# Optimization experiments

Measured on AMD Instinct MI355X. Metric: run time of the kernel, lower is better.

The kernel has to match this reference:

```python
"""Hybrid chunk-causal streaming-encoder block (Griffin-style parallel gated branches).

Per layer:
  u = RMSNorm(h)
  [q | k | v | u_ssm | gate_logits] = u @ W_in            (one combined input projection)
  A: chunked band attention (own chunk + 8 previous chunks, per-head clipped relative-position bias)
  B: S5 diagonal complex SSM (32 groups x 16 channels, 64-dim state per group, ZOH, associative scan),
     y = Re(C s) + D x, then GELU + GLU
  y_A = A @ W_A, y_B = B @ W_B                               (each branch to D_MODEL)
  h = h + (sigmoid(g_A) * y_A + sigmoid(g_B) * y_B) @ W_out
  h = h + relu(RMSNorm(h) @ W_1)^2 @ W_2                     (squared-ReLU MLP)
Final RMSNorm.

Input  x: (BATCH, SEQ, D_MODEL) float32; per-layer parameters carry a leading DEPTH axis.
Output:   (BATCH, SEQ, D_MODEL).
"""
import math
import jax, jax.numpy as jnp
from jax import lax

D_MODEL = 1024
BATCH = 16
SEQ = 4096
DEPTH = 1

CHUNK = 64
N_LEFT_CHUNKS = 8
BAND = N_LEFT_CHUNKS + 1
ATT_HEADS = 8
HEAD_DIM = 64
ATT_WIDTH = ATT_HEADS * HEAD_DIM
REL_CLIP = 128
SSM_WIDTH = D_MODEL // 2
SSM_GROUP = 16
SSM_GROUPS = SSM_WIDTH // SSM_GROUP
SSM_STATE = 64
N_BRANCH = 2
IN_WIDTH = 3 * ATT_WIDTH + SSM_WIDTH + N_BRANCH * D_MODEL
D_FF = 4 * D_MODEL
EPS = 1e-6
DT_MIN = 1e-3
DT_MAX = 1e-1
NEG_INF = -1e30


def rms_norm(x, g):
    xf = x.astype(jnp.float32)
    y = xf * lax.rsqrt(jnp.mean(xf * xf, axis=-1, keepdims=True) + EPS)
    return (y * g.astype(jnp.float32)).astype(x.dtype)


def chunked_band_attention(q, k, v, rel_bias):
    b, s, h, dh = q.shape
    nc = s // CHUNK
    pad = N_LEFT_CHUNKS * CHUNK
    qc = q.reshape(b, nc, CHUNK, h, dh)
    kp = jnp.pad(k, ((0, 0), (pad, 0), (0, 0), (0, 0))).reshape(b, nc + N_LEFT_CHUNKS, CHUNK, h, dh)
    vp = jnp.pad(v, ((0, 0), (pad, 0), (0, 0), (0, 0))).reshape(b, nc + N_LEFT_CHUNKS, CHUNK, h, dh)
    w = jnp.arange(BAND)
    band_idx = jnp.arange(nc)[:, None] + w[None, :]
    kb = kp[:, band_idx]
    vb = vp[:, band_idx]
    scores = jnp.einsum('bnchd,bnwjhd->bnhcwj', qc, kb).astype(jnp.float32) * (dh ** -0.5)
    c = jnp.arange(CHUNK)
    dist = (BAND - 1 - w)[None, :, None] * CHUNK + c[:, None, None] - c[None, None, :]
    bias = rel_bias.astype(jnp.float32)[:, jnp.clip(dist, -REL_CLIP, REL_CLIP) + REL_CLIP]
    valid = (jnp.arange(nc)[:, None] - N_LEFT_CHUNKS + w[None, :]) >= 0
    scores = jnp.where(valid[None, :, None, None, :, None], scores + bias[None, None], NEG_INF)
    probs = jax.nn.softmax(scores.reshape(b, nc, h, CHUNK, BAND * CHUNK), axis=-1)
    probs = probs.reshape(b, nc, h, CHUNK, BAND, CHUNK).astype(v.dtype)
    out = jnp.einsum('bnhcwj,bnwjhd->bnchd', probs, vb)
    return out.reshape(b, s, h * dh)


def s5_ssm(u, a_re, a_im, log_dt, b_re, b_im, c_re, c_im, d_skip):
    f32 = jnp.float32
    b, s, _ = u.shape
    uf = u.astype(f32).reshape(b, s, SSM_GROUPS, SSM_GROUP)
    lam = lax.complex(a_re.astype(f32), a_im.astype(f32))
    dt = jnp.exp(log_dt.astype(f32))[:, None]
    lam_bar = jnp.exp(lam * dt)
    b_bar = ((lam_bar - 1.0) / lam)[..., None] * lax.complex(b_re.astype(f32), b_im.astype(f32))
    bu = jnp.einsum('gph,bsgh->bsgp', b_bar, uf.astype(jnp.complex64))
    a_seq = jnp.broadcast_to(lam_bar, bu.shape)

    def combine(e1, e2):
        a1, x1 = e1
        a2, x2 = e2
        return a1 * a2, a2 * x1 + x2

    _, states = lax.associative_scan(combine, (a_seq, bu), axis=1)
    c_mat = lax.complex(c_re.astype(f32), c_im.astype(f32))
    y = jnp.einsum('ghp,bsgp->bsgh', c_mat, states).real + d_skip.astype(f32) * uf
    return y.reshape(b, s, SSM_WIDTH).astype(u.dtype)


def mixer_block(h, norm_g, w_in, b_gate, rel_bias, a_re, a_im, log_dt, b_re, b_im, c_re, c_im,
                d_skip, w_glu, w_proj_a, w_proj_b, w_out):
    b, s, _ = h.shape
    u = rms_norm(h, norm_g)
    z = u @ w_in
    q, k, v, us, zg = jnp.split(
        z, [ATT_WIDTH, 2 * ATT_WIDTH, 3 * ATT_WIDTH, 3 * ATT_WIDTH + SSM_WIDTH], axis=-1)
    heads = (b, s, ATT_HEADS, HEAD_DIM)
    att = chunked_band_attention(q.reshape(heads), k.reshape(heads), v.reshape(heads), rel_bias)
    y_a = att @ w_proj_a
    ys = jax.nn.gelu(s5_ssm(us, a_re, a_im, log_dt, b_re, b_im, c_re, c_im, d_skip))
    glu_v, glu_g = jnp.split(ys @ w_glu, 2, axis=-1)
    y_b = (glu_v * jax.nn.sigmoid(glu_g)) @ w_proj_b
    gates = jax.nn.sigmoid(zg + b_gate).reshape(b, s, N_BRANCH, D_MODEL)
    mixed = gates[:, :, 0] * y_a + gates[:, :, 1] * y_b
    return mixed @ w_out


def setup_inputs(seed: int = 0) -> dict:
    key = jax.random.key(seed)
    ks = jax.random.split(key, 24)
    L, G, P, Hg = DEPTH, SSM_GROUPS, SSM_STATE, SSM_GROUP
    nrm = lambda k, shape, scale: jax.random.normal(k, shape, jnp.float32) * scale
    x = jax.random.normal(ks[0], (BATCH, SEQ, D_MODEL), jnp.float32)
    norm_mix = 1.0 + nrm(ks[1], (L, D_MODEL), 0.01)
    w_in = nrm(ks[2], (L, D_MODEL, IN_WIDTH), D_MODEL ** -0.5)
    b_gate = nrm(ks[3], (L, N_BRANCH * D_MODEL), 0.01)
    rel_bias = nrm(ks[4], (L, ATT_HEADS, 2 * REL_CLIP + 1), 0.5)
    ssm_a_re = -0.5 * jnp.exp(nrm(ks[5], (L, G, P), 0.01))
    ssm_a_im = math.pi * jnp.arange(P, dtype=jnp.float32)[None, None, :] * (1.0 + nrm(ks[6], (L, G, P), 0.01))
    ssm_log_dt = jax.random.uniform(ks[7], (L, G), jnp.float32, math.log(DT_MIN), math.log(DT_MAX))
    ssm_b_re = nrm(ks[8], (L, G, P, Hg), (2.0 * Hg) ** -0.5)
    ssm_b_im = nrm(ks[9], (L, G, P, Hg), (2.0 * Hg) ** -0.5)
    ssm_c_re = nrm(ks[10], (L, G, Hg, P), (2.0 * P) ** -0.5)
    ssm_c_im = nrm(ks[11], (L, G, Hg, P), (2.0 * P) ** -0.5)
    ssm_d = nrm(ks[12], (L, G, Hg), 1.0)
    w_glu = nrm(ks[13], (L, SSM_WIDTH, 2 * SSM_WIDTH), SSM_WIDTH ** -0.5)
    w_proj_a = nrm(ks[14], (L, ATT_WIDTH, D_MODEL), ATT_WIDTH ** -0.5)
    w_proj_b = nrm(ks[15], (L, SSM_WIDTH, D_MODEL), SSM_WIDTH ** -0.5)
    w_out = nrm(ks[16], (L, D_MODEL, D_MODEL), D_MODEL ** -0.5)
    norm_ffn = 1.0 + nrm(ks[17], (L, D_MODEL), 0.01)
    w_ff1 = nrm(ks[18], (L, D_MODEL, D_FF), D_MODEL ** -0.5)
    w_ff2 = nrm(ks[19], (L, D_FF, D_MODEL), D_FF ** -0.5)
    norm_final = 1.0 + nrm(ks[20], (D_MODEL,), 0.01)
    return {'x': x, 'norm_mix': norm_mix, 'w_in': w_in, 'b_gate': b_gate, 'rel_bias': rel_bias,
            'ssm_a_re': ssm_a_re, 'ssm_a_im': ssm_a_im, 'ssm_log_dt': ssm_log_dt,
            'ssm_b_re': ssm_b_re, 'ssm_b_im': ssm_b_im, 'ssm_c_re': ssm_c_re, 'ssm_c_im': ssm_c_im,
            'ssm_d': ssm_d, 'w_glu': w_glu, 'w_proj_a': w_proj_a, 'w_proj_b': w_proj_b,
            'w_out': w_out, 'norm_ffn': norm_ffn, 'w_ff1': w_ff1, 'w_ff2': w_ff2,
            'norm_final': norm_final}


def reference(x, norm_mix, w_in, b_gate, rel_bias, ssm_a_re, ssm_a_im, ssm_log_dt,
              ssm_b_re, ssm_b_im, ssm_c_re, ssm_c_im, ssm_d, w_glu, w_proj_a, w_proj_b,
              w_out, norm_ffn, w_ff1, w_ff2, norm_final):
    h = x
    for l in range(DEPTH):
        h = h + mixer_block(h, norm_mix[l], w_in[l], b_gate[l], rel_bias[l], ssm_a_re[l], ssm_a_im[l],
                            ssm_log_dt[l], ssm_b_re[l], ssm_b_im[l], ssm_c_re[l], ssm_c_im[l],
                            ssm_d[l], w_glu[l], w_proj_a[l], w_proj_b[l], w_out[l])
        f = rms_norm(h, norm_ffn[l]) @ w_ff1[l]
        h = h + jnp.square(jax.nn.relu(f)) @ w_ff2[l]
    return rms_norm(h, norm_final)
```

## Files before the change

kernel.hip:

```cpp
#include <hip/hip_runtime.h>
#include <hip/hip_cooperative_groups.h>
#include <cstdio>
#include <cstdint>
namespace cg = cooperative_groups;
#ifndef ONE_LAUNCH
#define ONE_LAUNCH 1
#endif
#define DI __device__ __forceinline__
typedef float f32x2 __attribute__((ext_vector_type(2)));
typedef float f32x16 __attribute__((ext_vector_type(16)));
typedef unsigned u32x2 __attribute__((ext_vector_type(2)));
typedef short s16x4 __attribute__((ext_vector_type(4)));
typedef __bf16 bf2_t __attribute__((ext_vector_type(2)));
DI unsigned pkbf(float lo, float hi) { f32x2 v = {lo, hi}; return __builtin_bit_cast(unsigned, __builtin_convertvector(v, bf2_t)); }
DI float bf_lo(unsigned w) { return __uint_as_float(w << 16); }
DI float bf_hi(unsigned w) { return __uint_as_float(w & 0xffff0000u); }
DI float sigmoid_f(float x) { return __builtin_amdgcn_rcpf(1.0f + __expf(-x)); }
DI unsigned pk4u8(float a, float b, float c, float d) { return (unsigned)(a * 255.0f + 0.5f) | ((unsigned)(b * 255.0f + 0.5f) << 8) | ((unsigned)(c * 255.0f + 0.5f) << 16) | ((unsigned)(d * 255.0f + 0.5f) << 24); }
DI float u8f(unsigned w, int e) { return (float)((w >> (8 * e)) & 0xffu); }
namespace pg8 {
#define PG8_LAS __attribute__((address_space(3)))
typedef unsigned short bf16_t;
typedef short bf16x8 __attribute__((ext_vector_type(8)));
typedef float f32x4 __attribute__((ext_vector_type(4)));
// ... 306 lines not shown
constexpr int TOK = 65536, DM = 1024, SEQ = 4096, NCH = 64, NBC = 1024;
constexpr size_t MiB = 1u << 20;
constexpr size_t WS_ROWSS1 = 0, WS_ROWSS2 = 256 * 1024;
constexpr size_t WS_BAR = 512 * 1024, BAR_BYTES = 16384 + 256, WS_QCTR = WS_BAR + 14336, WS_PCNT = WS_BAR + 16384;
constexpr size_t WS_WIN = 1 * MiB, WS_WGLU = 9 * MiB, WS_WAB = 10 * MiB, WS_WOUT = 12 * MiB, WS_WFF1 = 14 * MiB, WS_WFF2 = 22 * MiB;
constexpr size_t WS_MCAT = 30 * MiB;
constexpr size_t WS_WEND = 102 * MiB;
constexpr size_t WS_SEND = 111 * MiB;
constexpr size_t WS_UC = 128 * MiB;
constexpr size_t WS_XN = 200 * MiB;
constexpr size_t WS_MIXED = 328 * MiB;
constexpr size_t WS_Q = 328 * MiB;
constexpr size_t WS_K = 392 * MiB;
constexpr size_t WS_VT = 456 * MiB;
constexpr size_t WS_GATES = 520 * MiB;
constexpr size_t WS_HB = 776 * MiB;
constexpr size_t WS_HID = 264 * MiB;
constexpr size_t WS_ATT = 904 * MiB;
constexpr size_t WS_H2B = 128 * MiB;
constexpr size_t WS_END = 968 * MiB;
constexpr int LDS_BYTES = 147456;
constexpr float LOG2E = 1.4426950408889634f;

struct Args { const float* in[21]; float* out; unsigned char* ws; int ph_lo, ph_hi; };

DI float wave_sum(float v) {
#pragma unroll
    for (int o = 1; o < 64; o <<= 1) v += __shfl_xor(v, o);
    return v;
}
DI void transpose_item(const float* W, int K, int N, bf16_t* WT, const float* sc, LAS float* scr, int k0, int n0, int sn0, int lane) {
    float wv[32];
#pragma unroll
    for (int i = 0; i < 32; ++i) wv[i] = W[(size_t)(k0 + 2 * i + (lane >> 5)) * N + sn0 + (lane & 31)];
#pragma unroll
    for (int i = 0; i < 32; ++i) { const int kk = 2 * i + (lane >> 5); float v = wv[i]; if (sc) v *= sc[k0 + kk]; scr[kk * 33 + (lane & 31)] = v; }
    asm volatile("s_waitcnt lgkmcnt(0)" ::: "memory");
    const int c = lane & 7;
#pragma unroll
    for (int j = 0; j < 4; ++j) { const int n = (lane >> 3) + 8 * j; const LAS float* s = scr + (8 * c) * 33 + n;
        u32x4 o; o.x = pkbf(s[0 * 33], s[1 * 33]); o.y = pkbf(s[2 * 33], s[3 * 33]); o.z = pkbf(s[4 * 33], s[5 * 33]); o.w = pkbf(s[6 * 33], s[7 * 33]);
        *(u32x4*)(WT + (size_t)(n0 + n) * K + k0 + 8 * c) = o; }
    asm volatile("s_waitcnt lgkmcnt(0)" ::: "memory");
}
constexpr int SL = 130;
DI void ssm_precompute(LAS unsigned char* lds, const Args& a, unsigned char* ws, int blk, int tid) {
    const int g = blk >> 2, r = blk & 3;
    LAS float* L = (LAS float*)lds; LAS float* Cc = L + 65 * SL + 2;     LAS float* Bb = Cc + 16 * SL; LAS bf16_t* KtR = (LAS bf16_t*)(Bb + 2048);
    const float *a_re = a.in[5], *a_im = a.in[6], *log_dt = a.in[7], *b_re = a.in[8], *b_im = a.in[9], *c_re = a.in[10], *c_im = a.in[11], *dsk = a.in[12];
    const double dt = exp((double)log_dt[g]);
    if (tid < 64) { const int p = tid; const double zr = (double)a_re[g * 64 + p] * dt, zi = (double)a_im[g * 64 + p] * dt;
        double s, c; sincos(zi, &s, &c); const double e = exp(zr); const double lr = e * c, li = e * s; double pr = 1.0, pi_ = 0.0;
        for (int d = 0; d < 65; ++d) { L[d * SL + p * 2] = (float)pr; L[d * SL + p * 2 + 1] = (float)pi_; const double nr = pr * lr - pi_ * li; pi_ = pr * li + pi_ * lr; pr = nr; } }
    for (int idx = tid; idx < 1024; idx += 512) { const int p = idx >> 4; const double ar = a_re[g * 64 + p], ai = a_im[g * 64 + p]; const double zr = ar * dt, zi = ai * dt;
        double s, c; sincos(zi, &s, &c); const double e = exp(zr); const double nr = e * c - 1.0, ni = e * s, den = ar * ar + ai * ai;
        const double qr = (nr * ar + ni * ai) / den, qi = (ni * ar - nr * ai) / den;
        const double br = b_re[g * 1024 + idx], bi = b_im[g * 1024 + idx];
        Bb[idx * 2] = (float)(qr * br - qi * bi); Bb[idx * 2 + 1] = (float)(qr * bi + qi * br);
        const int ch = idx >> 6, cp = idx & 63;
        Cc[ch * SL + cp * 2] = c_re[g * 1024 + idx]; Cc[ch * SL + cp * 2 + 1] = c_im[g * 1024 + idx]; }
    __syncthreads();
    {
        const int h = tid & 15, d0 = tid >> 4, d1 = d0 + 32;
        float acc0[16], acc1[16];
#pragma unroll
        for (int e = 0; e < 16; ++e) { acc0[e] = 0.f; acc1[e] = 0.f; }
        for (int p = 0; p < 64; ++p) { const f32x2 cv = *(const LAS f32x2*)(Cc + h * SL + p * 2), l0 = *(const LAS f32x2*)(L + d0 * SL + p * 2), l1 = *(const LAS f32x2*)(L + d1 * SL + p * 2);
            const float w0r = cv[0] * l0[0] - cv[1] * l0[1], w0i = cv[0] * l0[1] + cv[1] * l0[0], w1r = cv[0] * l1[0] - cv[1] * l1[1], w1i = cv[0] * l1[1] + cv[1] * l1[0];
            const LAS f32x4* bp = (const LAS f32x4*)(Bb + p * 32);
#pragma unroll
            for (int e2 = 0; e2 < 8; ++e2) { const f32x4 bb = bp[e2];
                acc0[2 * e2] += w0r * bb[0] - w0i * bb[1]; acc0[2 * e2 + 1] += w0r * bb[2] - w0i * bb[3];
                acc1[2 * e2] += w1r * bb[0] - w1i * bb[1]; acc1[2 * e2 + 1] += w1r * bb[2] - w1i * bb[3]; } }
        if (d0 == 0) {
#pragma unroll
            for (int e = 0; e < 16; ++e) if (e == h) acc0[e] += dsk[g * 16 + h]; }
        u32x4 w0a, w0b, w1a, w1b;
        w0a.x = pkbf(acc0[0], acc0[1]); w0a.y = pkbf(acc0[2], acc0[3]); w0a.z = pkbf(acc0[4], acc0[5]); w0a.w = pkbf(acc0[6], acc0[7]);
        w0b.x = pkbf(acc0[8], acc0[9]); w0b.y = pkbf(acc0[10], acc0[11]); w0b.z = pkbf(acc0[12], acc0[13]); w0b.w = pkbf(acc0[14], acc0[15]);
        w1a.x = pkbf(acc1[0], acc1[1]); w1a.y = pkbf(acc1[2], acc1[3]); w1a.z = pkbf(acc1[4], acc1[5]); w1a.w = pkbf(acc1[6], acc1[7]);
        w1b.x = pkbf(acc1[8], acc1[9]); w1b.y = pkbf(acc1[10], acc1[11]); w1b.z = pkbf(acc1[12], acc1[13]); w1b.w = pkbf(acc1[14], acc1[15]);
        LAS u32x4* k0 = (LAS u32x4*)(KtR + (h * 64 + 63 - d0) * 16); LAS u32x4* k1 = (LAS u32x4*)(KtR + (h * 64 + 63 - d1) * 16);
        k0[0] = w0a; k0[1] = w0b; k1[0] = w1a; k1[1] = w1b;
    }
    __syncthreads();
    bf16_t* Mg = (bf16_t*)(ws + WS_MCAT) + (size_t)g * 1024 * 1152;
    for (int idx = tid; idx < 256 * 128; idx += 512) { const int rl = idx >> 7, qt = idx & 127, n = r * 256 + rl, i = n >> 4, h = n & 15;
        u32x4 w = {0u, 0u, 0u, 0u};
        if ((qt >> 1) <= i) w = *(const LAS u32x4*)(KtR + (h * 64 + 63 - i) * 16 + qt * 8);
        *(u32x4*)(Mg + (size_t)n * 1152 + 128 + qt * 8) = w; }
    for (int idx = tid; idx < 256 * 64; idx += 512) { const int rl = idx >> 6, pp = idx & 63, n = r * 256 + rl, i = n >> 4, h = n & 15, p = (2 * pp) & 63; const bool im = pp >= 32;
        const f32x2 c0 = *(const LAS f32x2*)(Cc + h * SL + p * 2), c1 = *(const LAS f32x2*)(Cc + h * SL + p * 2 + 2), l0 = *(const LAS f32x2*)(L + (i + 1) * SL + p * 2), l1 = *(const LAS f32x2*)(L + (i + 1) * SL + p * 2 + 2);
        const float v0 = im ? -(c0[0] * l0[1] + c0[1] * l0[0]) : (c0[0] * l0[0] - c0[1] * l0[1]), v1 = im ? -(c1[0] * l1[1] + c1[1] * l1[0]) : (c1[0] * l1[0] - c1[1] * l1[1]);
        *(unsigned*)(Mg + (size_t)n * 1152 + 2 * pp) = pkbf(v0, v1); }
    bf16_t* Wg = (bf16_t*)(ws + WS_WEND) + (size_t)g * 128 * 1024;
    for (int idx = tid; idx < 32 * 128; idx += 512) { const int rl = idx >> 7, q = idx & 127, n = r * 32 + rl, p = n & 63, j = q >> 1, h0 = (q & 1) * 8; const bool im = n >= 64;
        const float lr = L[(63 - j) * SL + p * 2], li = L[(63 - j) * SL + p * 2 + 1]; f32x4 v0, v1;
#pragma unroll
        for (int e = 0; e < 8; ++e) { const float br = Bb[(p * 16 + h0 + e) * 2], bi = Bb[(p * 16 + h0 + e) * 2 + 1]; const float val = im ? (lr * bi + li * br) : (lr * br - li * bi); if (e < 4) v0[e] = val; else v1[e - 4] = val; }
        *(u32x4*)(Wg + (size_t)n * 1024 + q * 8) = pg8::pack8(v0, v1); }
    __syncthreads();
}
DI void prologue(LAS unsigned char* lds, const Args& a, unsigned char* ws, int blk, int G, int tid) {
    const int lane = tid & 63, wave = tid >> 6;
    float* rss = (float*)(ws + WS_ROWSS1);
    for (int i = blk * 512 + tid; i < 2 * TOK; i += G * 512) rss[i] = 0.f;
    for (int sb = blk; sb < 128; sb += G) ssm_precompute(lds, a, ws, sb, tid);
    LAS float* scr = (LAS float*)(lds + wave * 16384);
    constexpr int I_IN = 16 * 128, I_GLU = 8 * 32, I_A = 8 * 32, I_B = 8 * 32, I_OUT = 16 * 32, I_F1 = 16 * 128, I_F2 = 64 * 32;
    constexpr int NITEMS = I_IN + I_GLU + I_A + I_B + I_OUT + I_F1 + I_F2, NXN = TOK / 16;
    unsigned* qctr = (unsigned*)(ws + WS_QCTR);
    const float* x = a.in[0]; const f32x4* gm = (const f32x4*)a.in[1] + lane; bf16_t* XN = (bf16_t*)(ws + WS_XN);
    int shard_i = 0;
    for (;;) {
        const int shard = (blk + shard_i) & 7;
        int it = 0; if (lane == 0) it = (int)__hip_atomic_fetch_add(qctr + shard * 64, 1u, __ATOMIC_RELAXED, __HIP_MEMORY_SCOPE_AGENT);
        it = __builtin_amdgcn_readfirstlane(it) * 8 + shard;
        if (it >= NITEMS + NXN) { if (++shard_i == 8) break; continue; }
        if (it >= NITEMS) {
            const int m0 = (it - NITEMS) * 16;
            f32x4 gv[4];
#pragma unroll
            for (int j = 0; j < 4; ++j) gv[j] = gm[64 * j];
            for (int mb = m0; mb < m0 + 16; mb += 4) {
                f32x4 v[4][4];
#pragma unroll
                for (int r = 0; r < 4; ++r) { const f32x4* xr = (const f32x4*)(x + (size_t)(mb + r) * DM) + lane;
#pragma unroll
                    for (int j = 0; j < 4; ++j) v[r][j] = xr[64 * j]; }
#pragma unroll
                for (int r = 0; r < 4; ++r) { float s = 0.f;
#pragma unroll
                    for (int j = 0; j < 4; ++j) s += (v[r][j][0] * v[r][j][0] + v[r][j][1] * v[r][j][1]) + (v[r][j][2] * v[r][j][2] + v[r][j][3] * v[r][j][3]);
                    const float rs = 1.0f / sqrtf(wave_sum(s) * (1.0f / DM) + 1e-6f);
                    u32x2* o8 = (u32x2*)(XN + (size_t)(mb + r) * DM) + lane;
#pragma unroll
                    for (int j = 0; j < 4; ++j) { const f32x4 t = v[r][j] * rs * gv[j]; u32x2 w; w.x = pkbf(t[0], t[1]); w.y = pkbf(t[2], t[3]); o8[64 * j] = w; } } }
            continue;
        }
        int rr = it;
        if (rr < I_IN) { transpose_item(a.in[2], 1024, 4096, (bf16_t*)(ws + WS_WIN), nullptr, scr, 64 * (rr / 128), 32 * (rr % 128), 32 * (rr % 128), lane); continue; } rr -= I_IN;
        if (rr < I_GLU) { const int n0 = 32 * (rr % 32), sn0 = ((n0 & 255) >> 7) * 512 + 128 * (n0 >> 8) + (n0 & 127);
            transpose_item(a.in[13], 512, 1024, (bf16_t*)(ws + WS_WGLU), nullptr, scr, 64 * (rr / 32), n0, sn0, lane); continue; } rr -= I_GLU;
        if (rr < I_A) { transpose_item(a.in[14], 1024, 1024, (bf16_t*)(ws + WS_WAB), nullptr, scr, 64 * (rr / 32), 32 * (rr % 32), 32 * (rr % 32), lane); continue; } rr -= I_A;
        if (rr < I_B) { transpose_item(a.in[15], 1024, 1024, (bf16_t*)(ws + WS_WAB) + 512, nullptr, scr, 64 * (rr / 32), 32 * (rr % 32), 32 * (rr % 32), lane); continue; } rr -= I_B;
        if (rr < I_OUT) { transpose_item(a.in[16], 1024, 1024, (bf16_t*)(ws + WS_WOUT), nullptr, scr, 64 * (rr / 32), 32 * (rr % 32), 32 * (rr % 32), lane); continue; } rr -= I_OUT;
        if (rr < I_F1) { transpose_item(a.in[18], 1024, 4096, (bf16_t*)(ws + WS_WFF1), a.in[17], scr, 64 * (rr / 128), 32 * (rr % 128), 32 * (rr % 128), lane); continue; } rr -= I_F1;
        transpose_item(a.in[19], 4096, 1024, (bf16_t*)(ws + WS_WFF2), nullptr, scr, 64 * (rr / 32), 32 * (rr % 32), 32 * (rr % 32), lane);
    }
    __syncthreads();
}
#define MFMA32(a, b, c) __builtin_amdgcn_mfma_f32_32x32x16_bf16((a), (b), (c), 0, 0, 0)
DI int crow(int reg, int hh) { return (reg & 3) + 8 * (reg >> 2) + 4 * hh; }
constexpr int AT_KROW = 144, AT_VROW = 136, AT_KBUF = 64 * AT_KROW, AT_VBUF = 64 * AT_VROW, AT_BUF = AT_KBUF + AT_VBUF, AT_BIAS = 2 * AT_BUF, AT_TILES = 40960;
DI void attn_phase(LAS unsigned char* lds, const bf16_t* Q, bf16_t* ATT, const bf16_t* Kb, const bf16_t* VT, const float* rel_bias, unsigned* actr, int tid) {
    const int wave = tid >> 6, lane = tid & 63, c32 = lane & 31, hh = lane >> 5;
    LAS float* bt = (LAS float*)(lds + AT_BIAS); volatile LAS int* uq = (volatile LAS int*)(lds + AT_BIAS + 2048);
    const int srow = tid >> 3, spc = tid & 7;
    __syncthreads();
    if (tid == 0) uq[0] = (int)__hip_atomic_fetch_add(actr, 1u, __ATOMIC_RELAXED, __HIP_MEMORY_SCOPE_AGENT);
    __syncthreads();
    int cur = uq[0];
    {
        while (cur < 2048) {
            int nxt_ticket = 0;
            if (tid == 0) nxt_ticket = (int)__hip_atomic_fetch_add(actr, 1u, __ATOMIC_RELAXED, __HIP_MEMORY_SCOPE_AGENT);
            const int rank = cur >> 7, bh = cur & 127, b = bh >> 3, h = bh & 7, gidx = rank < 14 ? rank + 2 : 15 - rank;
            if (tid < 257) bt[tid] = rel_bias[h * 257 + tid] * LOG2E;
            __syncthreads();
            {
                LAS float* BT = (LAS float*)(lds + AT_TILES);
                for (int idx = tid; idx < 7 * 1024; idx += 512) { const int t = idx >> 10, q = (idx >> 8) & 3, ln = (idx >> 2) & 63, r = idx & 3;
                    int id = 32 * t - 32 + (ln & 31) - crow(4 * q + r, ln >> 5) + 128; id = id < 0 ? 0 : (id > 256 ? 256 : id); BT[idx] = bt[id]; }
            }
            const bf16_t* kg = Kb + ((size_t)b * SEQ + srow) * 512 + h * 64 + spc * 8;
            const bf16_t* vg = VT + ((size_t)(bh * 64 + srow)) * 4096 + spc * 8;
            const int n0 = gidx * 4, n = n0 + (wave >> 1), qi = (wave & 1) * 32 + c32;
            const int kc_lo = n0 >= 8 ? n0 - 8 : 0, kc_hi = n0 + 3;
            const size_t tok = (size_t)b * SEQ + n * 64 + qi;
            const bf16_t* qp = Q + tok * 512 + h * 64 + 32 * hh;
            bf16x8 qf[4];
#pragma unroll
            for (int s = 0; s < 4; ++s) qf[s] = *(const bf16x8*)(qp + 8 * s);
            f32x16 O0, O1;
#pragma unroll
            for (int e = 0; e < 16; ++e) { O0[e] = 0.f; O1[e] = 0.f; }
            float mref = 0.f, lsum = 0.f; bool fresh = true;
            u32x4 kreg = *(const u32x4*)(kg + (size_t)kc_lo * 64 * 512), vreg = *(const u32x4*)(vg + kc_lo * 64);
            for (int kc = kc_lo; kc <= kc_hi; ++kc) {
                LAS unsigned char* kb_ = lds + ((kc - kc_lo) & 1) * AT_BUF; LAS unsigned char* vb_ = kb_ + AT_KBUF;
                *(LAS u32x4*)(kb_ + srow * AT_KROW + spc * 16) = kreg;
                *(LAS u32x2*)(vb_ + srow * AT_VROW + spc * 16) = (u32x2){vreg.x, vreg.y}; *(LAS u32x2*)(vb_ + srow * AT_VROW + spc * 16 + 8) = (u32x2){vreg.z, vreg.w};
                __syncthreads();
                if (kc < kc_hi) { kreg = *(const u32x4*)(kg + (size_t)(kc + 1) * 64 * 512); vreg = *(const u32x4*)(vg + (kc + 1) * 64); }
                const int delta = n - kc;
                if (delta >= 0 && delta <= 8) {
                    f32x16 S0, S1;
                    if (delta >= 3) { const float ci = bt[256] - mref;
#pragma unroll
                        for (int e = 0; e < 16; ++e) { S0[e] = ci; S1[e] = ci; }
                    } else { const int qh = wave & 1; const LAS f32x4* t0p = (const LAS f32x4*)(lds + AT_TILES) + (2 * delta + qh + 1) * 256 + lane; const LAS f32x4* t1p = t0p - 256;
#pragma unroll
                        for (int q = 0; q < 4; ++q) { const f32x4 ta = t0p[q * 64], tb = t1p[q * 64];
#pragma unroll
                            for (int r = 0; r < 4; ++r) { S0[4 * q + r] = ta[r] - mref; S1[4 * q + r] = tb[r] - mref; } }
                    }
                    const LAS unsigned char* kp = kb_ + c32 * AT_KROW + 64 * hh;
#pragma unroll
                    for (int s = 0; s < 4; ++s) { const bf16x8 k0 = *(const LAS bf16x8*)(kp + 16 * s), k1 = *(const LAS bf16x8*)(kp + 32 * AT_KROW + 16 * s);
                        S0 = MFMA32(k0, qf[s], S0); S1 = MFMA32(k1, qf[s], S1); }
                    float cm = fmaxf(S0[0], S1[0]);
#pragma unroll
                    for (int e = 1; e < 16; ++e) cm = fmaxf(fmaxf(cm, S0[e]), S1[e]);
                    cm = fmaxf(cm, __shfl_xor(cm, 32));
                    if (fresh || __any(cm > 20.0f)) {
                        const float dm = (fresh || cm > 20.0f) ? cm : 0.f, sc = fresh ? 1.0f : __builtin_amdgcn_exp2f(-dm);
                        mref += dm; lsum *= sc;
#pragma unroll
                        for (int e = 0; e < 16; ++e) { S0[e] -= dm; S1[e] -= dm; O0[e] *= sc; O1[e] *= sc; }
                        fresh = false;
                    }
                    f32x2 ps2 = {0.f, 0.f};
#pragma unroll
                    for (int e = 0; e < 16; e += 2) { S0[e] = __builtin_amdgcn_exp2f(S0[e]); S0[e + 1] = __builtin_amdgcn_exp2f(S0[e + 1]); S1[e] = __builtin_amdgcn_exp2f(S1[e]); S1[e + 1] = __builtin_amdgcn_exp2f(S1[e + 1]);
                        ps2 += (f32x2){S0[e], S0[e + 1]}; ps2 += (f32x2){S1[e], S1[e + 1]}; }
                    lsum += ps2[0] + ps2[1];
                    const LAS unsigned char* vp = vb_ + c32 * AT_VROW + 8 * hh;
#pragma unroll
                    for (int kt = 0; kt < 2; ++kt)
#pragma unroll
                        for (int s2 = 0; s2 < 2; ++s2) {
                            const f32x16& S = kt ? S1 : S0;
                            u32x4 pw; pw.x = pkbf(S[8 * s2], S[8 * s2 + 1]); pw.y = pkbf(S[8 * s2 + 2], S[8 * s2 + 3]); pw.z = pkbf(S[8 * s2 + 4], S[8 * s2 + 5]); pw.w = pkbf(S[8 * s2 + 6], S[8 * s2 + 7]);
                            const bf16x8 pf = __builtin_bit_cast(bf16x8, pw);
                            const LAS unsigned char* v0p = vp + (32 * kt + 16 * s2) * 2;
                            const s16x4 a0 = *(const LAS s16x4*)v0p, a1 = *(const LAS s16x4*)(v0p + 16), c0 = *(const LAS s16x4*)(v0p + 32 * AT_VROW), c1 = *(const LAS s16x4*)(v0p + 32 * AT_VROW + 16);
                            const bf16x8 vf0 = {a0[0], a0[1], a0[2], a0[3], a1[0], a1[1], a1[2], a1[3]}, vf1 = {c0[0], c0[1], c0[2], c0[3], c1[0], c1[1], c1[2], c1[3]};
                            O0 = MFMA32(vf0, pf, O0); O1 = MFMA32(vf1, pf, O1);
                        }
                }
            }
            lsum += __shfl_xor(lsum, 32);
            const float inv = 1.0f / lsum;
            bf16_t* op = ATT + tok * 1024 + h * 64 + 4 * hh;
#pragma unroll
            for (int gq = 0; gq < 4; ++gq) { u32x2 w0, w1; w0.x = pkbf(O0[4 * gq] * inv, O0[4 * gq + 1] * inv); w0.y = pkbf(O0[4 * gq + 2] * inv, O0[4 * gq + 3] * inv);
                w1.x = pkbf(O1[4 * gq] * inv, O1[4 * gq + 1] * inv); w1.y = pkbf(O1[4 * gq + 2] * inv, O1[4 * gq + 3] * inv);
                *(u32x2*)(op + 8 * gq) = w0; *(u32x2*)(op + 32 + 8 * gq) = w1; }
            if (tid == 0) uq[0] = nxt_ticket;
            __syncthreads();
            cur = uq[0];
        }
    }
    __syncthreads();
}
DI void carry_scan(const Args& a, unsigned char* ws, int blk, int G, int tid) {
    const float* SEND = (const float*)(ws + WS_SEND); bf16_t* UC = (bf16_t*)(ws + WS_UC);
    if (tid < 128)
    for (int idx = blk * 128 + tid; idx < 32768; idx += G * 128) {
        const int p = idx & 63, g = (idx >> 6) & 31, b = idx >> 11;
        const float* sp = SEND + ((size_t)(b * 64) * 32 + g) * 128 + p;
        float sr[64], si[64];
#pragma unroll
        for (int ch = 0; ch < 64; ++ch) { sr[ch] = sp[(size_t)ch * 4096]; si[ch] = sp[(size_t)ch * 4096 + 64]; }
        const double dt = exp((double)a.in[7][g]); const double zr = (double)a.in[5][g * 64 + p] * dt * 64.0, zi = (double)a.in[6][g * 64 + p] * dt * 64.0;
        double s, c; sincos(zi, &s, &c); const double e = exp(zr); const float lr = (float)(e * c), li = (float)(e * s);
        float cr = 0.f, ci = 0.f;
        bf16_t* up = UC + ((size_t)(g * 1024 + b * 64)) * 1152 + p;
#pragma unroll
        for (int ch = 0; ch < 64; ++ch) { const unsigned w = pkbf(cr, ci); up[(size_t)ch * 1152] = (bf16_t)(w & 0xffffu); up[(size_t)ch * 1152 + 64] = (bf16_t)(w >> 16);
            const float nr = lr * cr - li * ci + sr[ch], ni = lr * ci + li * cr + si[ch]; cr = nr; ci = ni; }
    }
}
DI void final_norm(const Args& a, unsigned char* ws, int blk, int G, int tid) {
    const int lane = tid & 63, wave = tid >> 6, gw = blk * 8 + wave, NGW = G * 8;
    const float* rss = (const float*)(ws + WS_ROWSS2); const bf16_t* H2B = (const bf16_t*)(ws + WS_H2B);
    const f32x4* gm = (const f32x4*)a.in[20] + 2 * lane;
    f32x4 gv[2][2];
#pragma unroll
    for (int j = 0; j < 2; ++j) { gv[j][0] = gm[128 * j]; gv[j][1] = gm[128 * j + 1]; }
    for (int m = gw; m < TOK; m += 4 * NGW) {
        u32x4 w[4][2]; float rs[4];
#pragma unroll
        for (int r = 0; r < 4; ++r) { const int mm = m + r * NGW; if (mm < TOK) { const u32x4* hp = (const u32x4*)(H2B + (size_t)mm * DM) + lane; w[r][0] = hp[0]; w[r][1] = hp[64]; rs[r] = rss[mm]; } }
#pragma unroll
        for (int r = 0; r < 4; ++r) { const int mm = m + r * NGW; if (mm < TOK) { const float sc = 1.0f / sqrtf(rs[r] * (1.0f / DM) + 1e-6f); f32x4* o = (f32x4*)(a.out + (size_t)mm * DM) + 2 * lane;
#pragma unroll
            for (int j = 0; j < 2; ++j) { const u32x4 ww = w[r][j];
                o[128 * j] = (f32x4){bf_lo(ww.x), bf_hi(ww.x), bf_lo(ww.y), bf_hi(ww.y)} * sc * gv[j][0]; o[128 * j + 1] = (f32x4){bf_lo(ww.z), bf_hi(ww.z), bf_lo(ww.w), bf_hi(ww.w)} * sc * gv[j][1]; } } } }
}
#define XB_TMO      128
#define XB_XCNT(j)  (256  + 64 * (j))
#define XB_XSUB(j)  (1280 + 64 * (j))
#define XB_XGEN(j)  (2304 + 64 * (j))
#define XB_TOP      3328
#define XB_TOPGEN   3392
#define XCD_BAR_WORDS 3456
#define XB_SPIN_CAP (1u << 18)

__device__ __forceinline__ unsigned xb_ld(unsigned* p)              { return __hip_atomic_load(p, __ATOMIC_RELAXED, __HIP_MEMORY_SCOPE_AGENT); }
__device__ __forceinline__ unsigned xb_add(unsigned* p, unsigned v) { return __hip_atomic_fetch_add(p, v, __ATOMIC_RELAXED, __HIP_MEMORY_SCOPE_AGENT); }
__device__ __forceinline__ unsigned xb_xcc_id() { return (unsigned)__builtin_amdgcn_s_getreg((3 << 11) | 20) & 0xFu; }
#define XB_SPIN(cond, bar) do { unsigned _sp = 0; while (cond) { __builtin_amdgcn_s_sleep(1); \
    if ((++_sp & 255u) == 0u) { if (xb_ld(&(bar)[XB_TMO])) break; if (_sp > XB_SPIN_CAP) { atomicAdd(&(bar)[XB_TMO], 1u); break; } } } } while (0)

struct XcdBarrier {
    unsigned* bar; unsigned x;
    volatile LAS unsigned* st;
};

__device__ __forceinline__ XcdBarrier xcd_barrier_post(unsigned* bar, volatile LAS unsigned* st) {
    XcdBarrier b; b.bar = bar; b.x = xb_xcc_id(); b.st = st;
    if (threadIdx.x == 0) (void)xb_add(&bar[XB_XCNT(b.x)], 1u);
    return b;
}
__device__ __forceinline__ void xcd_barrier_complete(unsigned* bar, unsigned x, unsigned& nloc, unsigned& nx) {
    const unsigned G = gridDim.x * gridDim.y * gridDim.z;
    unsigned sum, cnt, mine, sp = 0u;
    for (;;) {
        sum = 0u; cnt = 0u; mine = 0u;
#pragma unroll
        for (unsigned j = 0; j < 16; ++j) { const unsigned c = xb_ld(&bar[XB_XCNT(j)]); sum += c; cnt += (c > 0u) ? 1u : 0u; mine = (j == x) ? c : mine; }
        if (sum == G) break;
        __builtin_amdgcn_s_sleep(1);
        if ((++sp & 255u) == 0u) { if (xb_ld(&bar[XB_TMO])) break; if (sp > XB_SPIN_CAP) { atomicAdd(&bar[XB_TMO], 1u); break; } }
    }
    nloc = mine > 0u ? mine : 1u; nx = cnt > 0u ? cnt : 1u;
}

__device__ __forceinline__ void xcd_barrier(const XcdBarrier& b) {
    asm volatile("s_waitcnt vmcnt(0)" ::: "memory");
    __syncthreads();
    if (threadIdx.x == 0) {
        unsigned* bar = b.bar;
        __builtin_amdgcn_s_waitcnt(0);
        unsigned nloc = b.st[0], nx = b.st[1];
        if (nloc == 0u) { xcd_barrier_complete(bar, b.x, nloc, nx); b.st[0] = nloc; b.st[1] = nx; }
        const unsigned old = xb_add(&bar[XB_XSUB(b.x)], 1u);
        const unsigned gen = old / nloc;
        if (old + 1u == (gen + 1u) * nloc) {
            __builtin_amdgcn_fence(__ATOMIC_RELEASE, "agent");
            asm volatile("s_waitcnt vmcnt(0)" ::: "memory");
            const unsigned og = xb_add(&bar[XB_TOP], 1u);
            const unsigned tg = og / nx;
            if (og + 1u == (tg + 1u) * nx) xb_add(&bar[XB_TOPGEN], 1u);
            else XB_SPIN(xb_ld(&bar[XB_TOPGEN]) == tg, bar);
            __builtin_amdgcn_fence(__ATOMIC_ACQUIRE, "agent");
            xb_add(&bar[XB_XGEN(b.x)], 1u);
            asm volatile("s_waitcnt vmcnt(0)" ::: "memory");
        } else {
            XB_SPIN(xb_ld(&bar[XB_XGEN(b.x)]) == gen, bar);
            __builtin_amdgcn_fence(__ATOMIC_ACQUIRE, "agent");
            asm volatile("s_waitcnt vmcnt(0)" ::: "memory");
        }
    }
    __syncthreads();
}

constexpr int N_PHASES = 11;
constexpr int LDS_BARST = 131072 + 64;
template <bool COOP> __global__ void __launch_bounds__(512, 2) fwd(Args a) {
    extern __shared__ __attribute__((aligned(16))) unsigned char lds_raw[];
    LAS unsigned char* lds = (LAS unsigned char*)lds_raw;
    const int tid = threadIdx.x, blk = blockIdx.x, G = gridDim.x; unsigned char* ws = a.ws;
    const int lo = a.ph_lo, hi = a.ph_hi;
#ifndef PROBE_PHASE
#define PROBE_PHASE -1
#endif
#define IN(k) (lo <= (k) && (k) < hi)
#define REP(k) for (int rep_ = 0; rep_ < ((k) == PROBE_PHASE ? 2 : 1); ++rep_)
#define SEAM(k) do { if constexpr (COOP) { if (IN(k) && IN((k) + 1)) xcd_barrier(bar); } } while (0)
    bf16_t *WIN = (bf16_t*)(ws + WS_WIN), *WGLU = (bf16_t*)(ws + WS_WGLU), *WAB = (bf16_t*)(ws + WS_WAB), *WOUT = (bf16_t*)(ws + WS_WOUT), *WFF1 = (bf16_t*)(ws + WS_WFF1), *WFF2 = (bf16_t*)(ws + WS_WFF2);
    bf16_t *MCAT = (bf16_t*)(ws + WS_MCAT), *WEND = (bf16_t*)(ws + WS_WEND), *UC = (bf16_t*)(ws + WS_UC), *XN = (bf16_t*)(ws + WS_XN), *AG = XN, *MIXED = (bf16_t*)(ws + WS_MIXED), *Qb = (bf16_t*)(ws + WS_Q), *Kb = (bf16_t*)(ws + WS_K), *YS = Kb;
    bf16_t *VT = (bf16_t*)(ws + WS_VT), *GATES = (bf16_t*)(ws + WS_GATES), *HB = (bf16_t*)(ws + WS_HB), *HID = (bf16_t*)(ws + WS_HID);
    float *SEND = (float*)(ws + WS_SEND), *RSS1 = (float*)(ws + WS_ROWSS1), *RSS2 = (float*)(ws + WS_ROWSS2);
    using namespace pg8;
    XcdBarrier bar; bar.bar = (unsigned*)(ws + WS_BAR); bar.x = 0; bar.st = (volatile LAS unsigned*)(lds + LDS_BARST);
    if constexpr (COOP) {
        if (tid == 0) { bar.st[0] = 0u; bar.st[1] = 0u; }
        __syncthreads();
        bar = xcd_barrier_post((unsigned*)(ws + WS_BAR), (volatile LAS unsigned*)(lds + LDS_BARST));
        if (hi > N_PHASES) cg::this_grid().sync();
    }
    if (IN(0)) REP(0) { prologue(lds, a, ws, blk, G, tid); }
    SEAM(0);
    if (IN(1)) REP(1) { Gemm g{XN, WIN, 1024, 1024, 1024, 256}; StaticOrder S; S.init(TOK, 4096, G, blk); EpiIn E{Qb, Kb, VT, UC, GATES, a.in[3]};
        gemm_phase<EpiIn, StaticOrder, true, true>(lds, g, S, E); }
    SEAM(1);
    if (IN(2)) REP(2) { { Gemm g{UC + 128, WEND, 1024, 1152, 1024, 128}; EndOrder S{G, blk}; EpiSend E{SEND}; gemm_phase<EpiSend, EndOrder, true, true>(lds, g, S, E); }
        attn_phase(lds, Qb, AG, Kb, VT, a.in[4], (unsigned*)(ws + WS_PCNT), tid); }
    SEAM(2);
    if (IN(3)) REP(3) { carry_scan(a, ws, blk, G, tid); }
    SEAM(3);
    if (IN(4)) REP(4) { Gemm g{UC, MCAT, 1152, 1152, 1152, 256}; OutOrder S{G, blk}; EpiSsmOut E{YS}; gemm_phase<EpiSsmOut, OutOrder, true, true>(lds, g, S, E); }
    SEAM(4);
    if (IN(5)) REP(5) { Gemm g{YS, WGLU, 512, 512, 512, 256}; StaticOrder S; S.init(TOK, 1024, G, blk); EpiGlu E{AG}; gemm_phase<EpiGlu, StaticOrder, true, true>(lds, g, S, E); }
    SEAM(5);
    if (IN(6)) REP(6) { Gemm g{AG, WAB, 1024, 1024, 1024, 256}; MixOrder S; S.B.init(TOK, 1024, G, blk); EpiMix E{GATES, MIXED}; gemm_phase<EpiMix, MixOrder, true, true>(lds, g, S, E); }
    SEAM(6);
    if (IN(7)) REP(7) { Gemm g{MIXED, WOUT, 1024, 1024, 1024, 256}; StaticOrder S; S.init(TOK, 1024, G, blk); EpiResid<false> E{a.in[0], nullptr, HB, RSS1};
        gemm_phase<EpiResid<false>, StaticOrder, true, true>(lds, g, S, E); }
    SEAM(7);
    if (IN(8)) REP(8) { Gemm g{HB, WFF1, 1024, 1024, 1024, 256}; StaticOrder S; S.init(TOK, 4096, G, blk); EpiFF1 E{RSS1, HID}; gemm_phase<EpiFF1, StaticOrder, true, true>(lds, g, S, E); }
    SEAM(8);
    if (IN(9)) REP(9) { Gemm g{HID, WFF2, 4096, 4096, 4096, 256}; StaticOrder S; S.init(TOK, 1024, G, blk); EpiResid<true> E{nullptr, HB, (bf16_t*)(ws + WS_H2B), RSS2};
        gemm_phase<EpiResid<true>, StaticOrder, true, true>(lds, g, S, E); }
    SEAM(9);
    if (IN(10)) REP(10) { final_norm(a, ws, blk, G, tid); }
#undef IN
#undef SEAM
}
extern "C" void kernel_launch(void* const* d_in, const int* in_sizes, int n_in, void* d_out, int out_size, void* d_ws, size_t ws_size, hipStream_t stream) {
    static int grid = 0;
    if (grid == 0) {
        if (n_in != 21 || in_sizes[0] != TOK * DM || out_size != TOK * DM || ws_size < WS_END) { fprintf(stderr, "kernel_launch: unexpected shapes (n_in %d, in0 %d, out %d, ws %zu)\n", n_in, n_in > 0 ? in_sizes[0] : -1, out_size, ws_size); grid = -1; return; }
        int dev = 0, cus = 0, per_cu = 0;
        hipGetDevice(&dev); hipDeviceGetAttribute(&cus, hipDeviceAttributeMultiprocessorCount, dev);
        hipFuncSetAttribute((const void*)fwd<true>, hipFuncAttributeMaxDynamicSharedMemorySize, LDS_BYTES);
        hipFuncSetAttribute((const void*)fwd<false>, hipFuncAttributeMaxDynamicSharedMemorySize, LDS_BYTES);
        hipOccupancyMaxActiveBlocksPerMultiprocessor(&per_cu, (const void*)fwd<true>, 512, LDS_BYTES);
        (void)hipGetLastError();
        if (per_cu < 1) { fprintf(stderr, "kernel_launch: occupancy query says %d workgroups per CU\n", per_cu); per_cu = 1; }
        grid = cus;
        if (grid > 256) grid = 256;
    }
    if (grid < 0) return;
    Args a{};
    for (int i = 0; i < 21; ++i) a.in[i] = (const float*)d_in[i];
    a.out = (float*)d_out; a.ws = (unsigned char*)d_ws;
    if (hipMemsetAsync((char*)d_ws + WS_BAR, 0, BAR_BYTES, stream) != hipSuccess) { fprintf(stderr, "kernel_launch: memset of the barrier words failed\n"); return; }
#if ONE_LAUNCH
    a.ph_lo = 0; a.ph_hi = N_PHASES;
    void* args[] = {&a};
    hipError_t e = hipLaunchCooperativeKernel((const void*)fwd<true>, dim3(grid), dim3(512), args, LDS_BYTES, stream);
    if (e != hipSuccess) fprintf(stderr, "cooperative launch failed: %s (grid %d)\n", hipGetErrorString(e), grid);
#else
    for (int li = 0; li < N_PHASES; ++li) { a.ph_lo = li; a.ph_hi = li + 1; hipLaunchKernelGGL(fwd<false>, dim3(grid), dim3(512), LDS_BYTES, stream, a); }
#endif
}
```

Baseline: 2.263 ms.

## Restructure band attention so each wave handles 64 queries and blocks cover two batches

The attention work item now covers two batch rows (two halves of the block each stage their own K/V tiles), and each wave processes 64 query rows against 32-key subtiles, so every K fragment read from LDS feeds two MFMAs and each V fragment feeds four. This halves the number of work tickets and cuts LDS fragment reads per MFMA, at the cost of more accumulator registers (four 32x32 output tiles per wave) and a larger LDS footprint with bias tiles moved higher. A probe hook that reruns the attention phase is also added, but it only compiles when PROBE_PHASE is 22.

```diff
diff --git a/kernel.hip b/kernel.hip
--- a/kernel.hip
+++ b/kernel.hip
@@ -482,105 +482,109 @@
 }
 #define MFMA32(a, b, c) __builtin_amdgcn_mfma_f32_32x32x16_bf16((a), (b), (c), 0, 0, 0)
 DI int crow(int reg, int hh) { return (reg & 3) + 8 * (reg >> 2) + 4 * hh; }
-constexpr int AT_KROW = 144, AT_VROW = 136, AT_KBUF = 64 * AT_KROW, AT_VBUF = 64 * AT_VROW, AT_BUF = AT_KBUF + AT_VBUF, AT_BIAS = 2 * AT_BUF, AT_TILES = 40960;
+constexpr int AT_KROW = 144, AT_VROW = 136, AT_KBUF = 64 * AT_KROW, AT_VBUF = 64 * AT_VROW, AT_SEL = AT_KBUF + AT_VBUF, AT_PAR = 2 * AT_SEL, AT_BIAS = 2 * AT_PAR, AT_UQ = AT_BIAS + 2048, AT_TILES = 77824;
+DI float max16(const f32x16& S) { float m = fmaxf(S[0], S[1]);
+#pragma unroll
+    for (int e = 2; e < 16; e += 2) m = fmaxf(fmaxf(m, S[e]), S[e + 1]);
+    return m; }
+DI float exp_sum16(f32x16& S) { f32x2 a = {0.f, 0.f};
+#pragma unroll
+    for (int e = 0; e < 16; e += 2) { S[e] = __builtin_amdgcn_exp2f(S[e]); S[e + 1] = __builtin_amdgcn_exp2f(S[e + 1]); a += (f32x2){S[e], S[e + 1]}; }
+    return a[0] + a[1]; }
+DI bf16x8 pack_half(const f32x16& S, int s2) { u32x4 pw; pw.x = pkbf(S[8 * s2], S[8 * s2 + 1]); pw.y = pkbf(S[8 * s2 + 2], S[8 * s2 + 3]); pw.z = pkbf(S[8 * s2 + 4], S[8 * s2 + 5]); pw.w = pkbf(S[8 * s2 + 6], S[8 * s2 + 7]); return __builtin_bit_cast(bf16x8, pw); }
 DI void attn_phase(LAS unsigned char* lds, const bf16_t* Q, bf16_t* ATT, const bf16_t* Kb, const bf16_t* VT, const float* rel_bias, unsigned* actr, int tid) {
-    const int wave = tid >> 6, lane = tid & 63, c32 = lane & 31, hh = lane >> 5;
-    LAS float* bt = (LAS float*)(lds + AT_BIAS); volatile LAS int* uq = (volatile LAS int*)(lds + AT_BIAS + 2048);
-    const int srow = tid >> 3, spc = tid & 7;
+    const int wave = tid >> 6, lane = tid & 63, c32 = lane & 31, hh = lane >> 5, sel = wave >> 2;
+    LAS float* bt = (LAS float*)(lds + AT_BIAS); volatile LAS int* uq = (volatile LAS int*)(lds + AT_UQ);
+    const int ssel = tid >> 8, srow = (tid & 255) >> 3, spc = tid & 7;
     __syncthreads();
     if (tid == 0) uq[0] = (int)__hip_atomic_fetch_add(actr, 1u, __ATOMIC_RELAXED, __HIP_MEMORY_SCOPE_AGENT);
     __syncthreads();
     int cur = uq[0];
-    {
-        while (cur < 2048) {
-            int nxt_ticket = 0;
-            if (tid == 0) nxt_ticket = (int)__hip_atomic_fetch_add(actr, 1u, __ATOMIC_RELAXED, __HIP_MEMORY_SCOPE_AGENT);
-            const int rank = cur >> 7, bh = cur & 127, b = bh >> 3, h = bh & 7, gidx = rank < 14 ? rank + 2 : 15 - rank;
-            if (tid < 257) bt[tid] = rel_bias[h * 257 + tid] * LOG2E;
+    while (cur < 1024) {
+        int nxt_ticket = 0;
+        if (tid == 0) nxt_ticket = (int)__hip_atomic_fetch_add(actr, 1u, __ATOMIC_RELAXED, __HIP_MEMORY_SCOPE_AGENT);
+        const int rank = cur >> 6, bp = (cur & 63) >> 3, h = cur & 7, gidx = rank < 14 ? rank + 2 : 15 - rank, n0 = gidx * 4;
+        if (tid < 257) bt[tid] = rel_bias[h * 257 + tid] * LOG2E;
+        __syncthreads();
+        {
+            LAS float* BT = (LAS float*)(lds + AT_TILES);
+            for (int idx = tid; idx < 7 * 1024; idx += 512) { const int t = idx >> 10, q = (idx >> 8) & 3, ln = (idx >> 2) & 63, r = idx & 3;
+                int id = 32 * t - 32 + (ln & 31) - crow(4 * q + r, ln >> 5) + 128; id = id < 0 ? 0 : (id > 256 ? 256 : id); BT[idx] = bt[id]; }
+        }
+        const int bw = bp + 8 * sel, bs = bp + 8 * ssel, n = n0 + (wave & 3);
+        const bf16_t* kg = Kb + ((size_t)bs * SEQ + srow) * 512 + h * 64 + spc * 8;
+        const bf16_t* vg = VT + ((size_t)((bs * 8 + h) * 64 + srow)) * 4096 + spc * 8;
+        const int kc_lo = n0 >= 8 ? n0 - 8 : 0, kc_hi = n0 + 3;
+        const size_t tok0 = (size_t)bw * SEQ + n * 64 + c32;
+        bf16x8 qf0[4], qf1[4];
+#pragma unroll
+        for (int s = 0; s < 4; ++s) { qf0[s] = *(const bf16x8*)(Q + tok0 * 512 + h * 64 + 32 * hh + 8 * s); qf1[s] = *(const bf16x8*)(Q + (tok0 + 32) * 512 + h * 64 + 32 * hh + 8 * s); }
+        f32x16 O00, O01, O10, O11;
+#pragma unroll
+        for (int e = 0; e < 16; ++e) { O00[e] = 0.f; O01[e] = 0.f; O10[e] = 0.f; O11[e] = 0.f; }
+        float mref0 = 0.f, mref1 = 0.f, lsum0 = 0.f, lsum1 = 0.f; bool fresh = true;
+        u32x4 k0r = *(const u32x4*)(kg + (size_t)kc_lo * 64 * 512), k1r = *(const u32x4*)(kg + (size_t)kc_lo * 64 * 512 + 32 * 512), v0r = *(const u32x4*)(vg + kc_lo * 64), v1r = *(const u32x4*)(vg + kc_lo * 64 + 32 * 4096);
+        for (int kc = kc_lo; kc <= kc_hi; ++kc) {
+            LAS unsigned char* base = lds + ((kc - kc_lo) & 1) * AT_PAR;
+            { LAS unsigned char* kw = base + ssel * AT_SEL; LAS unsigned char* vw = kw + AT_KBUF;
+              *(LAS u32x4*)(kw + srow * AT_KROW + spc * 16) = k0r; *(LAS u32x4*)(kw + (srow + 32) * AT_KROW + spc * 16) = k1r;
+              *(LAS u32x2*)(vw + srow * AT_VROW + spc * 16) = (u32x2){v0r.x, v0r.y}; *(LAS u32x2*)(vw + srow * AT_VROW + spc * 16 + 8) = (u32x2){v0r.z, v0r.w};
+              *(LAS u32x2*)(vw + (srow + 32) * AT_VROW + spc * 16) = (u32x2){v1r.x, v1r.y}; *(LAS u32x2*)(vw + (srow + 32) * AT_VROW + spc * 16 + 8) = (u32x2){v1r.z, v1r.w}; }
             __syncthreads();
-            {
-                LAS float* BT = (LAS float*)(lds + AT_TILES);
-                for (int idx = tid; idx < 7 * 1024; idx += 512) { const int t = idx >> 10, q = (idx >> 8) & 3, ln = (idx >> 2) & 63, r = idx & 3;
-                    int id = 32 * t - 32 + (ln & 31) - crow(4 * q + r, ln >> 5) + 128; id = id < 0 ? 0 : (id > 256 ? 256 : id); BT[idx] = bt[id]; }
-            }
-            const bf16_t* kg = Kb + ((size_t)b * SEQ + srow) * 512 + h * 64 + spc * 8;
-            const bf16_t* vg = VT + ((size_t)(bh * 64 + srow)) * 4096 + spc * 8;
-            const int n0 = gidx * 4, n = n0 + (wave >> 1), qi = (wave & 1) * 32 + c32;
-            const int kc_lo = n0 >= 8 ? n0 - 8 : 0, kc_hi = n0 + 3;
-            const size_t tok = (size_t)b * SEQ + n * 64 + qi;
-            const bf16_t* qp = Q + tok * 512 + h * 64 + 32 * hh;
-            bf16x8 qf[4];
-#pragma unroll
-            for (int s = 0; s < 4; ++s) qf[s] = *(const bf16x8*)(qp + 8 * s);
-            f32x16 O0, O1;
-#pragma unroll
-            for (int e = 0; e < 16; ++e) { O0[e] = 0.f; O1[e] = 0.f; }
-            float mref = 0.f, lsum = 0.f; bool fresh = true;
-            u32x4 kreg = *(const u32x4*)(kg + (size_t)kc_lo * 64 * 512), vreg = *(const u32x4*)(vg + kc_lo * 64);
-            for (int kc = kc_lo; kc <= kc_hi; ++kc) {
-                LAS unsigned char* kb_ = lds + ((kc - kc_lo) & 1) * AT_BUF; LAS unsigned char* vb_ = kb_ + AT_KBUF;
-                *(LAS u32x4*)(kb_ + srow * AT_KROW + spc * 16) = kreg;
-                *(LAS u32x2*)(vb_ + srow * AT_VROW + spc * 16) = (u32x2){vreg.x, vreg.y}; *(LAS u32x2*)(vb_ + srow * AT_VROW + spc * 16 + 8) = (u32x2){vreg.z, vreg.w};
-                __syncthreads();
-                if (kc < kc_hi) { kreg = *(const u32x4*)(kg + (size_t)(kc + 1) * 64 * 512); vreg = *(const u32x4*)(vg + (kc + 1) * 64); }
-                const int delta = n - kc;
-                if (delta >= 0 && delta <= 8) {
+            if (kc < kc_hi) { const size_t ko = (size_t)(kc + 1) * 64 * 512; k0r = *(const u32x4*)(kg + ko); k1r = *(const u32x4*)(kg + ko + 32 * 512); v0r = *(const u32x4*)(vg + (kc + 1) * 64); v1r = *(const u32x4*)(vg + (kc + 1) * 64 + 32 * 4096); }
+            const int delta = n - kc;
+            if (delta >= 0 && delta <= 8) {
+                const LAS unsigned char* kb_ = base + sel * AT_SEL; const LAS unsigned char* vb_ = kb_ + AT_KBUF;
+#pragma unroll
+                for (int kt = 0; kt < 2; ++kt) {
                     f32x16 S0, S1;
-                    if (delta >= 3) { const float ci = bt[256] - mref;
-#pragma unroll
-                        for (int e = 0; e < 16; ++e) { S0[e] = ci; S1[e] = ci; }
-                    } else { const int qh = wave & 1; const LAS f32x4* t0p = (const LAS f32x4*)(lds + AT_TILES) + (2 * delta + qh + 1) * 256 + lane; const LAS f32x4* t1p = t0p - 256;
+                    if (delta >= 3) { const float cf = bt[256], c0 = cf - mref0, c1 = cf - mref1;
+#pragma unroll
+                        for (int e = 0; e < 16; ++e) { S0[e] = c0; S1[e] = c1; }
+                    } else { const LAS f32x4* t0p = (const LAS f32x4*)(lds + AT_TILES) + (2 * delta - kt + 1) * 256 + lane; const LAS f32x4* t1p = t0p + 256;
 #pragma unroll
                         for (int q = 0; q < 4; ++q) { const f32x4 ta = t0p[q * 64], tb = t1p[q * 64];
 #pragma unroll
-                            for (int r = 0; r < 4; ++r) { S0[4 * q + r] = ta[r] - mref; S1[4 * q + r] = tb[r] - mref; } }
+                            for (int r = 0; r < 4; ++r) { S0[4 * q + r] = ta[r] - mref0; S1[4 * q + r] = tb[r] - mref1; } }
                     }
-                    const LAS unsigned char* kp = kb_ + c32 * AT_KROW + 64 * hh;
-#pragma unroll
-                    for (int s = 0; s < 4; ++s) { const bf16x8 k0 = *(const LAS bf16x8*)(kp + 16 * s), k1 = *(const LAS bf16x8*)(kp + 32 * AT_KROW + 16 * s);
-                        S0 = MFMA32(k0, qf[s], S0); S1 = MFMA32(k1, qf[s], S1); }
-                    float cm = fmaxf(S0[0], S1[0]);
-#pragma unroll
-                    for (int e = 1; e < 16; ++e) cm = fmaxf(fmaxf(cm, S0[e]), S1[e]);
-                    cm = fmaxf(cm, __shfl_xor(cm, 32));
-                    if (fresh || __any(cm > 20.0f)) {
-                        const float dm = (fresh || cm > 20.0f) ? cm : 0.f, sc = fresh ? 1.0f : __builtin_amdgcn_exp2f(-dm);
-                        mref += dm; lsum *= sc;
-#pragma unroll
-                        for (int e = 0; e < 16; ++e) { S0[e] -= dm; S1[e] -= dm; O0[e] *= sc; O1[e] *= sc; }
+                    const LAS unsigned char* kp = kb_ + (32 * kt + c32) * AT_KROW + 64 * hh;
+#pragma unroll
+                    for (int s = 0; s < 4; ++s) { const bf16x8 kf = *(const LAS bf16x8*)(kp + 16 * s); S0 = MFMA32(kf, qf0[s], S0); S1 = MFMA32(kf, qf1[s], S1); }
+                    float cm0 = max16(S0), cm1 = max16(S1);
+                    cm0 = fmaxf(cm0, __shfl_xor(cm0, 32)); cm1 = fmaxf(cm1, __shfl_xor(cm1, 32));
+                    if (fresh || __any(fmaxf(cm0, cm1) > 20.0f)) {
+                        const float d0 = (fresh || cm0 > 20.0f) ? cm0 : 0.f, d1 = (fresh || cm1 > 20.0f) ? cm1 : 0.f;
+                        const float s0 = fresh ? 1.0f : __builtin_amdgcn_exp2f(-d0), s1 = fresh ? 1.0f : __builtin_amdgcn_exp2f(-d1);
+                        mref0 += d0; mref1 += d1; lsum0 *= s0; lsum1 *= s1;
+#pragma unroll
+                        for (int e = 0; e < 16; ++e) { S0[e] -= d0; S1[e] -= d1; O00[e] *= s0; O10[e] *= s0; O01[e] *= s1; O11[e] *= s1; }
                         fresh = false;
                     }
-                    f32x2 ps2 = {0.f, 0.f};
-#pragma unroll
-                    for (int e = 0; e < 16; e += 2) { S0[e] = __builtin_amdgcn_exp2f(S0[e]); S0[e + 1] = __builtin_amdgcn_exp2f(S0[e + 1]); S1[e] = __builtin_amdgcn_exp2f(S1[e]); S1[e + 1] = __builtin_amdgcn_exp2f(S1[e + 1]);
-                        ps2 += (f32x2){S0[e], S0[e + 1]}; ps2 += (f32x2){S1[e], S1[e + 1]}; }
-                    lsum += ps2[0] + ps2[1];
-                    const LAS unsigned char* vp = vb_ + c32 * AT_VROW + 8 * hh;
-#pragma unroll
-                    for (int kt = 0; kt < 2; ++kt)
-#pragma unroll
-                        for (int s2 = 0; s2 < 2; ++s2) {
-                            const f32x16& S = kt ? S1 : S0;
-                            u32x4 pw; pw.x = pkbf(S[8 * s2], S[8 * s2 + 1]); pw.y = pkbf(S[8 * s2 + 2], S[8 * s2 + 3]); pw.z = pkbf(S[8 * s2 + 4], S[8 * s2 + 5]); pw.w = pkbf(S[8 * s2 + 6], S[8 * s2 + 7]);
-                            const bf16x8 pf = __builtin_bit_cast(bf16x8, pw);
-                            const LAS unsigned char* v0p = vp + (32 * kt + 16 * s2) * 2;
-                            const s16x4 a0 = *(const LAS s16x4*)v0p, a1 = *(const LAS s16x4*)(v0p + 16), c0 = *(const LAS s16x4*)(v0p + 32 * AT_VROW), c1 = *(const LAS s16x4*)(v0p + 32 * AT_VROW + 16);
-                            const bf16x8 vf0 = {a0[0], a0[1], a0[2], a0[3], a1[0], a1[1], a1[2], a1[3]}, vf1 = {c0[0], c0[1], c0[2], c0[3], c1[0], c1[1], c1[2], c1[3]};
-                            O0 = MFMA32(vf0, pf, O0); O1 = MFMA32(vf1, pf, O1);
-                        }
+                    lsum0 += exp_sum16(S0); lsum1 += exp_sum16(S1);
+                    const LAS unsigned char* vp = vb_ + c32 * AT_VROW + 8 * hh + 64 * kt;
+#pragma unroll
+                    for (int s2 = 0; s2 < 2; ++s2) {
+                        const bf16x8 p0 = pack_half(S0, s2), p1 = pack_half(S1, s2);
+                        const LAS unsigned char* v0p = vp + 32 * s2;
+                        const s16x4 a0 = *(const LAS s16x4*)v0p, a1 = *(const LAS s16x4*)(v0p + 16), c0 = *(const LAS s16x4*)(v0p + 32 * AT_VROW), c1 = *(const LAS s16x4*)(v0p + 32 * AT_VROW + 16);
+                        const bf16x8 vf0 = {a0[0], a0[1], a0[2], a0[3], a1[0], a1[1], a1[2], a1[3]}, vf1 = {c0[0], c0[1], c0[2], c0[3], c1[0], c1[1], c1[2], c1[3]};
+                        O00 = MFMA32(vf0, p0, O00); O01 = MFMA32(vf0, p1, O01); O10 = MFMA32(vf1, p0, O10); O11 = MFMA32(vf1, p1, O11);
+                    }
                 }
             }
-            lsum += __shfl_xor(lsum, 32);
-            const float inv = 1.0f / lsum;
-            bf16_t* op = ATT + tok * 1024 + h * 64 + 4 * hh;
-#pragma unroll
-            for (int gq = 0; gq < 4; ++gq) { u32x2 w0, w1; w0.x = pkbf(O0[4 * gq] * inv, O0[4 * gq + 1] * inv); w0.y = pkbf(O0[4 * gq + 2] * inv, O0[4 * gq + 3] * inv);
-                w1.x = pkbf(O1[4 * gq] * inv, O1[4 * gq + 1] * inv); w1.y = pkbf(O1[4 * gq + 2] * inv, O1[4 * gq + 3] * inv);
-                *(u32x2*)(op + 8 * gq) = w0; *(u32x2*)(op + 32 + 8 * gq) = w1; }
-            if (tid == 0) uq[0] = nxt_ticket;
-            __syncthreads();
-            cur = uq[0];
         }
+        lsum0 += __shfl_xor(lsum0, 32); lsum1 += __shfl_xor(lsum1, 32);
+        const float inv0 = 1.0f / lsum0, inv1 = 1.0f / lsum1;
+        bf16_t* op0 = ATT + tok0 * 1024 + h * 64 + 4 * hh; bf16_t* op1 = op0 + 32 * 1024;
+#pragma unroll
+        for (int gq = 0; gq < 4; ++gq) { u32x2 w;
+            w.x = pkbf(O00[4 * gq] * inv0, O00[4 * gq + 1] * inv0); w.y = pkbf(O00[4 * gq + 2] * inv0, O00[4 * gq + 3] * inv0); *(u32x2*)(op0 + 8 * gq) = w;
+            w.x = pkbf(O10[4 * gq] * inv0, O10[4 * gq + 1] * inv0); w.y = pkbf(O10[4 * gq + 2] * inv0, O10[4 * gq + 3] * inv0); *(u32x2*)(op0 + 32 + 8 * gq) = w;
+            w.x = pkbf(O01[4 * gq] * inv1, O01[4 * gq + 1] * inv1); w.y = pkbf(O01[4 * gq + 2] * inv1, O01[4 * gq + 3] * inv1); *(u32x2*)(op1 + 8 * gq) = w;
+            w.x = pkbf(O11[4 * gq] * inv1, O11[4 * gq + 1] * inv1); w.y = pkbf(O11[4 * gq + 2] * inv1, O11[4 * gq + 3] * inv1); *(u32x2*)(op1 + 32 + 8 * gq) = w; }
+        if (tid == 0) uq[0] = nxt_ticket;
+        __syncthreads();
+        cur = uq[0];
     }
     __syncthreads();
 }
@@ -718,7 +722,12 @@
         gemm_phase<EpiIn, StaticOrder, true, true>(lds, g, S, E); }
     SEAM(1);
     if (IN(2)) REP(2) { { Gemm g{UC + 128, WEND, 1024, 1152, 1024, 128}; EndOrder S{G, blk}; EpiSend E{SEND}; gemm_phase<EpiSend, EndOrder, true, true>(lds, g, S, E); }
-        attn_phase(lds, Qb, AG, Kb, VT, a.in[4], (unsigned*)(ws + WS_PCNT), tid); }
+        attn_phase(lds, Qb, AG, Kb, VT, a.in[4], (unsigned*)(ws + WS_PCNT), tid);
+#if PROBE_PHASE == 22
+        if constexpr (COOP) { xcd_barrier(bar); if (blk == 0 && tid == 0) __hip_atomic_store((unsigned*)(ws + WS_PCNT), 0u, __ATOMIC_RELAXED, __HIP_MEMORY_SCOPE_AGENT); xcd_barrier(bar);
+            attn_phase(lds, Qb, AG, Kb, VT, a.in[4], (unsigned*)(ws + WS_PCNT), tid); }
+#endif
+        }
     SEAM(2);
     if (IN(3)) REP(3) { carry_scan(a, ws, blk, G, tid); }
     SEAM(3);
```

After: 2.253 ms. About the same (-0.4%).
